# Kernel optimization log

Hardware: AMD Instinct MI355X
Metric: run time of the kernel (lower is better)

The kernel has to match this reference:

```python
"""Hybrid chunk-causal streaming encoder trunk: DEPTH layers, each a single pre-RMSNorm mixer sub-layer with four parallel token mixers (HGRN2, GLA, chunked spatial-gating MLP, RG-LRU). A single combined input projection feeds all four mixers, their Mamba-style SiLU gate paths and the per-branch merge gates. Each branch is projected to D_MODEL, the branches are merged by per-channel sigmoid gates, then one output projection and a residual add. A final RMSNorm follows the last layer.
Input x: (BATCH, SEQ, D_MODEL); output: (BATCH, SEQ, D_MODEL).
"""
import jax, jax.numpy as jnp
from jax import lax
import numpy as np

D_MODEL = 1024
BATCH = 8
SEQ = 4096
DEPTH = 2

CHUNK = 64
BRANCH_W = 512
N_BRANCH = 4
NORM_EPS = 1e-6
SQRT_EPS = 1e-12
HG_HEADS = 4
HG_DK = 128
HG_DV = BRANCH_W // HG_HEADS
GLA_HEADS = 4
GLA_DK = 64
GLA_DV = BRANCH_W // GLA_HEADS
GLA_RANK = 16
GLA_TAU = 16.0
SG_GROUPS = 4
SG_LEN = 128
SG_GW = BRANCH_W // SG_GROUPS
LRU_HEADS = 4
LRU_HD = BRANCH_W // LRU_HEADS
CONV_WIDTH = 4
RG_C = 8.0

IN_SPLITS = (HG_HEADS * HG_DK, HG_HEADS * HG_DK, BRANCH_W, BRANCH_W,
             GLA_HEADS * GLA_DK, GLA_HEADS * GLA_DK, BRANCH_W, BRANCH_W,
             GLA_RANK,
             BRANCH_W, BRANCH_W, BRANCH_W,
             BRANCH_W, BRANCH_W,
             N_BRANCH * D_MODEL)
N_IN = sum(IN_SPLITS)


def rms_norm(x, w):
    xf = x.astype(jnp.float32)
    y = xf * lax.rsqrt(jnp.mean(xf * xf, axis=-1, keepdims=True) + NORM_EPS)
    return (y * w.astype(jnp.float32)).astype(x.dtype)


def head_rms_norm(o, w):
    y = o * lax.rsqrt(jnp.mean(o * o, axis=-1, keepdims=True) + NORM_EPS) * w.astype(jnp.float32)
    return y.reshape(o.shape[0], o.shape[1], -1)


def chunk_gated_linear_attention(q, k, v, log_decay):
    '''o_t = S_t^T q_t with S_t = diag(exp(g_t)) S_{t-1} + k_t v_t^T, per head.
    q, k, log_decay: (B, S, H, K); v: (B, S, H, V). Chunkwise: exact intra-chunk part, carried state between chunks.'''
    bsz, seqlen, nh, dk = q.shape
    dv = v.shape[-1]
    n = seqlen // CHUNK

    def to_chunks(t):
        return t.astype(jnp.float32).reshape(bsz, n, CHUNK, nh, t.shape[-1]).transpose(1, 0, 3, 2, 4)

    qc, kc, vc, gc = to_chunks(q), to_chunks(k), to_chunks(v), to_chunks(log_decay)
    bc = jnp.cumsum(gc, axis=3)
    causal = jnp.tril(jnp.ones((CHUNK, CHUNK), dtype=bool))[:, :, None]
    causal_f = causal.astype(jnp.float32)

    def step(state, inp):
        qi, ki, vi, bi = inp
        diff = bi[:, :, :, None, :] - bi[:, :, None, :, :]
        decay = jnp.exp(jnp.where(causal, diff, 0.0)) * causal_f
        scores = jnp.sum(qi[:, :, :, None, :] * decay * ki[:, :, None, :, :], axis=-1)
        o = (jnp.einsum('bhij,bhjv->bhiv', scores, vi)
             + jnp.einsum('bhik,bhkv->bhiv', qi * jnp.exp(bi), state))
        b_last = bi[:, :, -1:, :]
        state = (jnp.exp(b_last[:, :, 0, :, None]) * state
                 + jnp.einsum('bhjk,bhjv->bhkv', ki * jnp.exp(b_last - bi), vi))
        return state, o

    s0 = jnp.zeros((bsz, nh, dk, dv), jnp.float32)
    _, o = lax.scan(step, s0, (qc, kc, vc, bc))
    return o.transpose(1, 0, 3, 2, 4).reshape(bsz, seqlen, nh, dv)


def hgrn2_branch(q, f_logit, inp, gate, lb, norm_w):
    bsz, seqlen, _ = q.shape
    z = f_logit.astype(jnp.float32).reshape(bsz, seqlen, HG_HEADS, HG_DK)
    lbh = lb.reshape(HG_HEADS, HG_DK)
    forget = lbh + (1.0 - lbh) * jax.nn.sigmoid(z)
    log_f = jnp.log(forget)
    key = (1.0 - lbh) * jax.nn.sigmoid(-z)
    qh = q.reshape(bsz, seqlen, HG_HEADS, HG_DK) * (HG_DK ** -0.5)
    vh = inp.reshape(bsz, seqlen, HG_HEADS, HG_DV)
    o = chunk_gated_linear_attention(qh, key, vh, log_f)
    return head_rms_norm(o, norm_w).astype(q.dtype) * jax.nn.silu(gate)


def gla_branch(q, k, v, gate, lowrank, gk_w, gk_b, norm_w):
    bsz, seqlen, _ = q.shape
    gk = (lowrank @ gk_w + gk_b).astype(jnp.float32)
    log_alpha = (jax.nn.log_sigmoid(gk) / GLA_TAU).reshape(bsz, seqlen, GLA_HEADS, GLA_DK)
    qh = q.reshape(bsz, seqlen, GLA_HEADS, GLA_DK) * (GLA_DK ** -0.5)
    kh = k.reshape(bsz, seqlen, GLA_HEADS, GLA_DK)
    vh = v.reshape(bsz, seqlen, GLA_HEADS, GLA_DV)
    o = chunk_gated_linear_attention(qh, kh, vh, log_alpha)
    return head_rms_norm(o, norm_w).astype(q.dtype) * jax.nn.silu(gate)


def spatial_gating_branch(u, v, gate, ln_w, ln_b, w_s, b_s):
    bsz, seqlen, _ = u.shape
    u = jax.nn.gelu(u, approximate=False)
    v = jax.nn.gelu(v, approximate=False)
    vf = v.astype(jnp.float32)
    mu = jnp.mean(vf, axis=-1, keepdims=True)
    var = jnp.mean(jnp.square(vf - mu), axis=-1, keepdims=True)
    vn = ((vf - mu) * lax.rsqrt(var + NORM_EPS) * ln_w.astype(jnp.float32) + ln_b.astype(jnp.float32)).astype(u.dtype)
    vr = vn.reshape(bsz, seqlen // SG_LEN, SG_LEN, SG_GROUPS, SG_GW)
    blk = jnp.arange(SG_LEN) // CHUNK
    mask = (blk[None, :] <= blk[:, None]).astype(w_s.dtype)
    mixed = jnp.einsum('gij,bnjgc->bnigc', w_s * mask, vr) + b_s.T[None, None, :, :, None]
    return u * mixed.reshape(bsz, seqlen, BRANCH_W) * jax.nn.silu(gate)


def rglru_branch(xr, gate, conv_w, conv_b, w_a, b_a, w_x, b_x, lam):
    bsz, seqlen, _ = xr.shape
    xp = jnp.pad(xr, ((0, 0), (CONV_WIDTH - 1, 0), (0, 0)))
    xc = conv_b
    for tap in range(CONV_WIDTH):
        xc = xc + xp[:, tap:tap + seqlen] * conv_w[tap]
    xh = xc.reshape(bsz, seqlen, LRU_HEADS, LRU_HD)
    r = jax.nn.sigmoid(jnp.einsum('bshi,hij->bshj', xh, w_a).reshape(bsz, seqlen, BRANCH_W) + b_a)
    ig = jax.nn.sigmoid(jnp.einsum('bshi,hij->bshj', xh, w_x).reshape(bsz, seqlen, BRANCH_W) + b_x)
    log_a = -RG_C * r.astype(jnp.float32) * jax.nn.softplus(-lam.astype(jnp.float32))
    a = jnp.exp(log_a)
    bterm = jnp.sqrt(jnp.maximum(-jnp.expm1(2.0 * log_a), SQRT_EPS)) * (ig * xc).astype(jnp.float32)

    def combine(left, right):
        a1, b1 = left
        a2, b2 = right
        return a1 * a2, a2 * b1 + b2

    _, h = lax.associative_scan(combine, (a, bterm), axis=1)
    return h.astype(xr.dtype) * jax.nn.silu(gate)


def setup_inputs(seed: int = 0) -> dict:
    key = jax.random.key(seed)
    ks = jax.random.split(key, 24)
    f32 = jnp.float32
    nrm = lambda k, shape, s: jax.random.normal(k, shape, f32) * s
    u_a = jax.random.uniform(ks[20], (DEPTH, BRANCH_W), f32, 0.9, 0.999)
    sig_l = u_a ** (1.0 / RG_C)
    return {
        'x': jax.random.normal(ks[0], (BATCH, SEQ, D_MODEL), f32),
        'norm_w': 1.0 + nrm(ks[1], (DEPTH, D_MODEL), 0.01),
        'w_in': nrm(ks[2], (DEPTH, D_MODEL, N_IN), D_MODEL ** -0.5),
        'hg_lb_logits': nrm(ks[3], (DEPTH, HG_HEADS * HG_DK), 1.0),
        'hg_norm_w': 1.0 + nrm(ks[4], (DEPTH, HG_DV), 0.01),
        'gla_gk_w': nrm(ks[5], (DEPTH, GLA_RANK, GLA_HEADS * GLA_DK), GLA_RANK ** -0.5),
        'gla_gk_b': nrm(ks[6], (DEPTH, GLA_HEADS * GLA_DK), 0.1),
        'gla_norm_w': 1.0 + nrm(ks[7], (DEPTH, GLA_DV), 0.01),
        'sg_ln_w': 1.0 + nrm(ks[8], (DEPTH, BRANCH_W), 0.01),
        'sg_ln_b': nrm(ks[9], (DEPTH, BRANCH_W), 0.01),
        'sg_w': nrm(ks[10], (DEPTH, SG_GROUPS, SG_LEN, SG_LEN), 0.5 * SG_LEN ** -0.5),
        'sg_b': 1.0 + nrm(ks[11], (DEPTH, SG_GROUPS, SG_LEN), 0.1),
        'lru_conv_w': nrm(ks[12], (DEPTH, CONV_WIDTH, BRANCH_W), CONV_WIDTH ** -0.5),
        'lru_conv_b': nrm(ks[13], (DEPTH, BRANCH_W), 0.01),
        'lru_w_a': nrm(ks[14], (DEPTH, LRU_HEADS, LRU_HD, LRU_HD), LRU_HD ** -0.5),
        'lru_b_a': nrm(ks[15], (DEPTH, BRANCH_W), 0.1),
        'lru_w_x': nrm(ks[16], (DEPTH, LRU_HEADS, LRU_HD, LRU_HD), LRU_HD ** -0.5),
        'lru_b_x': nrm(ks[17], (DEPTH, BRANCH_W), 0.1),
        'lru_lambda': jnp.log(sig_l) - jnp.log1p(-sig_l),
        'w_branch': nrm(ks[18], (DEPTH, N_BRANCH, BRANCH_W, D_MODEL), BRANCH_W ** -0.5),
        'w_out': nrm(ks[19], (DEPTH, D_MODEL, D_MODEL), D_MODEL ** -0.5),
        'final_norm_w': 1.0 + nrm(ks[21], (D_MODEL,), 0.01),
    }


def reference(x, norm_w, w_in, hg_lb_logits, hg_norm_w, gla_gk_w, gla_gk_b, gla_norm_w,
              sg_ln_w, sg_ln_b, sg_w, sg_b, lru_conv_w, lru_conv_b, lru_w_a, lru_b_a,
              lru_w_x, lru_b_x, lru_lambda, w_branch, w_out, final_norm_w):
    bsz, seqlen, _ = x.shape
    p = jax.nn.softmax(hg_lb_logits.astype(jnp.float32), axis=0)
    lower_bounds = jnp.cumsum(p, axis=0) - p[0:1]
    offsets = [int(o) for o in np.cumsum(IN_SPLITS)[:-1]]
    h = x
    for l in range(DEPTH):
        z = rms_norm(h, norm_w[l])
        proj = z @ w_in[l]
        (hq, hf, hi, hg, gq, gk, gv, gg, glr, su, sv, sgt, rx, rg, mg) = jnp.split(proj, offsets, axis=-1)
        y_a = hgrn2_branch(hq, hf, hi, hg, lower_bounds[l], hg_norm_w[l])
        y_b = gla_branch(gq, gk, gv, gg, glr, gla_gk_w[l], gla_gk_b[l], gla_norm_w[l])
        y_c = spatial_gating_branch(su, sv, sgt, sg_ln_w[l], sg_ln_b[l], sg_w[l], sg_b[l])
        y_d = rglru_branch(rx, rg, lru_conv_w[l], lru_conv_b[l], lru_w_a[l], lru_b_a[l],
                           lru_w_x[l], lru_b_x[l], lru_lambda[l])
        gates = jax.nn.sigmoid(mg.reshape(bsz, seqlen, N_BRANCH, D_MODEL))
        branches = (y_a, y_b, y_c, y_d)
        merged = gates[:, :, 0] * (branches[0] @ w_branch[l, 0])
        for bi in range(1, N_BRANCH):
            merged = merged + gates[:, :, bi] * (branches[bi] @ w_branch[l, bi])
        h = h + merged @ w_out[l]
    return rms_norm(h, final_norm_w)
```

## Files before the change

### kernel.hip

```cpp
#include <hip/hip_runtime.h>
#include <hip/hip_cooperative_groups.h>
#include <cstdio>
#include <cstdint>
namespace cg = cooperative_groups;

#define LAS __attribute__((address_space(3)))
typedef unsigned short bf16_t;
typedef short bf16x8 __attribute__((ext_vector_type(8)));
typedef float f32x4 __attribute__((ext_vector_type(4)));
typedef unsigned u32x4 __attribute__((ext_vector_type(4)));
typedef unsigned u32x2 __attribute__((ext_vector_type(2)));

constexpr int DM = 1024, SEQ = 4096, NTOK = 32768, TH = 16384  , NIN = 10256;
constexpr int NP = 7168, NG1 = 6400;
constexpr int C_HG = 0, C_GG = 512, C_SGT = 1024, C_RG = 1536;
constexpr int C_HQ = 2048, C_HF = 2560, C_HI = 3072, C_GQ = 3584, C_GK = 3840, C_GV = 4096, C_GKL = 4608, C_SU = 4864, C_SV = 5376, C_RX = 5888;
constexpr int C_PA = 6400  , C_Z = 6656  ;
constexpr int C_MERGED = 2048;
constexpr int LDS_BYTES = 147456;
constexpr float NORM_EPS = 1e-6f;

constexpr size_t WS_PROJ = 0;
constexpr size_t WS_GATES = WS_PROJ + (size_t)TH * NP * 2;
constexpr size_t WS_W1T = WS_GATES + (size_t)TH * 4096 * 2;
constexpr size_t WS_WMG = WS_W1T + (size_t)2 * NG1 * 1024 * 2;
constexpr size_t WS_WB = WS_WMG + (size_t)2 * 4096 * 1024 * 2;
constexpr size_t WS_WO = WS_WB + (size_t)2 * 1024 * 2048 * 2;
constexpr size_t WS_HB = WS_WO + (size_t)2 * 1024 * 1024 * 2;
constexpr size_t WS_PART = WS_HB + (size_t)TH * 1024 * 2;
constexpr size_t WS_RSTD = WS_PART + (size_t)TH * 1024 * 4;
constexpr size_t WS_ESCA = WS_RSTD + (size_t)TH * 4;
constexpr size_t WS_ESCB = WS_ESCA + (size_t)16 * 64 * 3 * 128 * 4;
constexpr size_t WS_CAR = WS_ESCB + (size_t)16 * 64 * 3 * 64 * 4;
constexpr size_t WS_HIN = WS_CAR + (size_t)4 * 64 * 512 * 2 * 4;
constexpr size_t WS_CTL = WS_HIN + (size_t)4 * 64 * 512 * 4;
constexpr size_t WS_BAR = WS_CTL + 4096;
constexpr size_t WS_END = WS_BAR + 16384;

struct Params { const float* in[22]; float* out; unsigned char* ws; };

__device__ __forceinline__ float bf2f(bf16_t b) { return __uint_as_float(((unsigned)b) << 16); }
typedef __bf16 bf16n2 __attribute__((ext_vector_type(2)));
typedef float f32x2 __attribute__((ext_vector_type(2)));
__device__ __forceinline__ unsigned cvt_pk_bf16(float lo, float hi) { const f32x2 v = {lo, hi}; const bf16n2 b = __builtin_convertvector(v, bf16n2); unsigned r; __builtin_memcpy(&r, &b, 4); return r; }
__device__ __forceinline__ bf16_t f2bf(float f) { return (bf16_t)(cvt_pk_bf16(f, 0.f) & 0xffffu); }
__device__ __forceinline__ float sigm(float x) { return __builtin_amdgcn_rcpf(1.0f + __expf(-x)); }
__device__ __forceinline__ float silu(float x) { return x * sigm(x); }
__device__ __forceinline__ float gelu_erf(float v) {
    const float av = fabsf(v), t = __builtin_amdgcn_rcpf(av * 0.2316418882f + 1.0f);
    float q = t * 0.5307027145f + (-0.7265760135f); q = q * t + 0.7107068705f; q = q * t + (-0.142248368f); q = q * t + 0.127414796f; q = q * t;
    const float e = __builtin_amdgcn_exp2f((v * v) * (-0.72134752044f));
    const float m = v * (q * e);
    return v < 0.f ? m : v - m;
}
__device__ __forceinline__ float wave_sum(float v) {
#pragma unroll
    for (int o = 32; o >= 1; o >>= 1) v += __shfl_xor(v, o);
    return v;
}
__device__ __forceinline__ int opaque_tid() { int t = threadIdx.x; asm volatile("" : "+v"(t)); return t; }
__device__ __forceinline__ int opaque_s(int v) { asm volatile("" : "+s"(v)); return v; }

namespace gm {
constexpr int BM = 256, BK = 64, HALF = 128, HTB = HALF * BK * 2, STAGE_BYTES = 8 * HTB, NXCD = 8, WGM = 8;
// ... 9 lines not shown
    const int nig = WGM * nN, gid = wgid / nig, fm = gid * WGM, gsz = (nM - fm) < WGM ? (nM - fm) : WGM;
    pm = fm + ((wgid % nig) % gsz); pn = (wgid % nig) / gsz;
}
struct StaticOrder {
    const char* Abase; const char* Bbase; size_t tA, tB; int nM, nN, lim, G, c;
    __device__ void init(const void* A, const void* B, int lda, int ldb, int M, int N, int G_, int c_, int lim_ = -1) {
        Abase = (const char*)A; Bbase = (const char*)B; tA = (size_t)BM * lda * 2; tB = (size_t)BM * ldb * 2; nM = M / BM; nN = N / BM; lim = lim_ < 0 ? nM * nN : lim_; G = G_; c = c_; }
    __device__ bool next(int i, Unit& u) const {
        const long L = (long)i * G + c; if (L >= lim) return false;
        tile_map((int)L, nM, nN, u.pm, u.pn); u.aux = 0;
        u.A = Abase + (size_t)u.pm * tA; u.B = Bbase + (size_t)u.pn * tB; return true;
    }
};
struct InProjOrder {
    const char* Abase; const char* B0; const char* B1; size_t tA, tB; int nx, G, c;
    __device__ bool next(int i, Unit& u) const {
        const long L = (long)i * G + c;
        if (L < 1600) { tile_map((int)L, 64, 25, u.pm, u.pn); u.aux = 0; u.B = B0 + (size_t)u.pn * tB; }
        else if (L < 1600 + nx) { tile_map(1024 - nx + (int)(L - 1600), 64, 16, u.pm, u.pn); u.aux = 1; u.B = B1 + (size_t)u.pn * tB; }
        else return false;
        u.A = Abase + (size_t)u.pm * tA; return true;
    }
};
struct BranchOrder {
    const char* Abase; const char* Bbase; size_t tA, tB; int G, c;
    __device__ bool next(int i, Unit& u) const {
        const int tt = c + (i >> 2) * G; if (tt >= 256) return false;
        const int b = i & 3; u.pm = tt >> 2; u.pn = tt & 3; u.aux = b;
        u.A = Abase + (size_t)u.pm * tA + (size_t)b * 1024; u.B = Bbase + (size_t)u.pn * tB + (size_t)b * 1024; return true;
    }
};

template <int ACT> struct EpiRowScaleBf16 {
    static constexpr bool PERM = true;
    bf16_t* O; int ldc; const float* rstd;
    __device__ __forceinline__ void operator()(const f32x4 (&acc)[2][2][4][2], const Unit& u, int wr, int wc, int fr, int fq) const {
        const int row0 = u.pm * BM + wr * 64 + fr, col0 = u.pn * BM + wc * 32 + 8 * fq;
        float rs[2][4];
#pragma unroll
        for (int ai = 0; ai < 2; ++ai)
#pragma unroll
            for (int m = 0; m < 4; ++m) rs[ai][m] = rstd[row0 + ai * HALF + m * 16];
#pragma unroll
        for (int ai = 0; ai < 2; ++ai)
#pragma unroll
            for (int m = 0; m < 4; ++m) { const int row = row0 + ai * HALF + m * 16; bf16_t* rowp = O + (size_t)row * ldc + col0;
#pragma unroll
                for (int bj = 0; bj < 2; ++bj) { f32x4 v0 = acc[ai][bj][m][0] * rs[ai][m], v1 = acc[ai][bj][m][1] * rs[ai][m];
                    if (ACT == 1) {
#pragma unroll
                        for (int j = 0; j < 4; ++j) { v0[j] = sigm(v0[j]); v1[j] = sigm(v1[j]); } }
                    u32x4 w; w.x = cvt_pk_bf16(v0[0], v0[1]); w.y = cvt_pk_bf16(v0[2], v0[3]); w.z = cvt_pk_bf16(v1[0], v1[1]); w.w = cvt_pk_bf16(v1[2], v1[3]);
                    *(u32x4*)(rowp + bj * HALF) = w; } }
    }
};
struct EpiInProj {
    static constexpr bool PERM = true;
    EpiRowScaleBf16<0> e0; EpiRowScaleBf16<1> e1;
    __device__ __forceinline__ void operator()(const f32x4 (&acc)[2][2][4][2], const Unit& u, int wr, int wc, int fr, int fq) const {
        if (u.aux) e1(acc, u, wr, wc, fr, fq); else e0(acc, u, wr, wc, fr, fq); }
};
struct EpiBranch {
    static constexpr bool PERM = true;
    const bf16_t* gates; bf16_t* part; bf16_t* merged; int ldm;
    __device__ __forceinline__ void operator()(const f32x4 (&acc)[2][2][4][2], const Unit& u, int wr, int wc, int fr, int fq) const {
        const int row0 = u.pm * BM + wr * 64 + fr, col0 = u.pn * BM + wc * 32 + 8 * fq; const int b = u.aux;
#pragma unroll
        for (int ai = 0; ai < 2; ++ai) {
            u32x4 g[4][2], pv[4][2];
#pragma unroll
            for (int m = 0; m < 4; ++m) { const int row = row0 + ai * HALF + m * 16;
#pragma unroll
                for (int bj = 0; bj < 2; ++bj) { g[m][bj] = *(const u32x4*)(gates + (size_t)row * 4096 + b * 1024 + col0 + bj * HALF);
                    if (b > 0) pv[m][bj] = *(const u32x4*)(part + (size_t)row * 1024 + col0 + bj * HALF); } }
#pragma unroll
            for (int m = 0; m < 4; ++m) { const int row = row0 + ai * HALF + m * 16;
#pragma unroll
                for (int bj = 0; bj < 2; ++bj) { const u32x4 gg = g[m][bj];
                    f32x4 g0, g1;
                    g0[0] = __uint_as_float(gg.x << 16); g0[1] = __uint_as_float(gg.x & 0xffff0000u); g0[2] = __uint_as_float(gg.y << 16); g0[3] = __uint_as_float(gg.y & 0xffff0000u);
                    g1[0] = __uint_as_float(gg.z << 16); g1[1] = __uint_as_float(gg.z & 0xffff0000u); g1[2] = __uint_as_float(gg.w << 16); g1[3] = __uint_as_float(gg.w & 0xffff0000u);
                    f32x4 v0 = acc[ai][bj][m][0] * g0, v1 = acc[ai][bj][m][1] * g1;
                    if (b > 0) { const u32x4 pp = pv[m][bj];
                        v0[0] += __uint_as_float(pp.x << 16); v0[1] += __uint_as_float(pp.x & 0xffff0000u); v0[2] += __uint_as_float(pp.y << 16); v0[3] += __uint_as_float(pp.y & 0xffff0000u);
                        v1[0] += __uint_as_float(pp.z << 16); v1[1] += __uint_as_float(pp.z & 0xffff0000u); v1[2] += __uint_as_float(pp.w << 16); v1[3] += __uint_as_float(pp.w & 0xffff0000u); }
                    u32x4 w; w.x = cvt_pk_bf16(v0[0], v0[1]); w.y = cvt_pk_bf16(v0[2], v0[3]); w.z = cvt_pk_bf16(v1[0], v1[1]); w.w = cvt_pk_bf16(v1[2], v1[3]);
                    if (b < 3) *(u32x4*)(part + (size_t)row * 1024 + col0 + bj * HALF) = w;
                    else *(u32x4*)(merged + (size_t)row * ldm + col0 + bj * HALF) = w; } }
            asm volatile("" ::: "memory"); }
    }
};
struct EpiResidual {
    static constexpr bool PERM = false;
    const float* src; float* dst;
    __device__ __forceinline__ void operator()(const f32x4 (&acc)[2][2][4][2], const Unit& u, int wr, int wc, int fr, int fq) const {
        const int row0 = u.pm * BM + wr * 64 + fr, col0 = u.pn * BM + wc * 32 + 4 * fq;
#pragma unroll
        for (int ai = 0; ai < 2; ++ai) {
            f32x4 sv[4][2][2];
#pragma unroll
            for (int m = 0; m < 4; ++m) { const size_t off = (size_t)(row0 + ai * HALF + m * 16) * 1024 + col0;
#pragma unroll
                for (int bj = 0; bj < 2; ++bj)
#pragma unroll
                    for (int n = 0; n < 2; ++n) sv[m][bj][n] = *(const f32x4*)(src + off + bj * HALF + n * 16); }
#pragma unroll
            for (int m = 0; m < 4; ++m) { const size_t off = (size_t)(row0 + ai * HALF + m * 16) * 1024 + col0;
#pragma unroll
                for (int bj = 0; bj < 2; ++bj)
#pragma unroll
                    for (int n = 0; n < 2; ++n) *(f32x4*)(dst + off + bj * HALF + n * 16) = sv[m][bj][n] + acc[ai][bj][m][n]; }
            asm volatile("" ::: "memory"); }
    }
};

template <class Epi, class Sched>
__device__ __forceinline__ void gemm_phase(LAS unsigned char* lds, const Sched& S, const Epi& E, const int K, const int lda, const int ldb) {
    const int tid = opaque_tid(), wid = __builtin_amdgcn_readfirstlane(tid >> 6), lane = tid & 63, wr = wid >> 2, wc = wid & 3, fr = lane & 15, fq = lane >> 4;
    const int nt = K / BK;
    unsigned voffA[2], voffB[2];
#pragma unroll
    for (int i = 0; i < 2; ++i) { int R, C; stage_rc(tid * 16 + i * 8192, R, C); const int Rb = Epi::PERM ? ((R & ~31) + perm32(R & 31)) : R;
        voffA[i] = (unsigned)(R * lda + C) * 2u; voffB[i] = (unsigned)(Rb * ldb + C) * 2u; }
    const size_t kstep = (size_t)(BK * 2);
    const size_t hstepA = (size_t)HALF * lda * 2, hstepB = (size_t)HALF * ldb * 2;
    const unsigned ldsw = (unsigned)wid * 1024u;
    const int aoff = lds_byte(wr * 64 + fr, fq * 8), boff = lds_byte(wc * 32 + fr, fq * 8);
#define PG8_SA(b, h) (((b) * 2 + (h)) * HTB)
#define PG8_SB(b, h) ((4 + (b) * 2 + (h)) * HTB)
#define PG8_STAGE(bufoff, gbase, voff) do { _Pragma("unroll") for (int _i = 0; _i < 2; ++_i) \
        __builtin_amdgcn_global_load_lds((const unsigned*)((const char*)(gbase) + (voff)[_i]), (LAS unsigned*)(lds + (bufoff) + ldsw + _i * 8192), 16, 0, 0); } while (0)
#define PG8_LDA(dst, b, h) do { _Pragma("unroll") for (int m = 0; m < 4; ++m) _Pragma("unroll") for (int k = 0; k < 2; ++k) dst[m][k] = *(const LAS bf16x8*)(lds + PG8_SA(b, h) + aoff + m * 2048 + k * 1024); } while (0)
#define PG8_LDB(dst, b, h) do { _Pragma("unroll") for (int n = 0; n < 2; ++n) _Pragma("unroll") for (int k = 0; k < 2; ++k) dst[n][k] = *(const LAS bf16x8*)(lds + PG8_SB(b, h) + boff + n * 2048 + k * 1024); } while (0)
#define PG8_MMA(ai, bj, At, Bt) do { __builtin_amdgcn_s_setprio(1); _Pragma("unroll") for (int m = 0; m < 4; ++m) _Pragma("unroll") for (int n = 0; n < 2; ++n) _Pragma("unroll") for (int k = 0; k < 2; ++k) \
        acc[ai][bj][m][n] = __builtin_amdgcn_mfma_f32_16x16x32_bf16(Bt[n][k], At[m][k], acc[ai][bj][m][n], 0, 0, 0); __builtin_amdgcn_s_setprio(0); } while (0)
#define PG8_WAIT_V(n) asm volatile("s_waitcnt vmcnt(" #n ")" ::: "memory")
#define PG8_WAIT_L(n) asm volatile("s_waitcnt lgkmcnt(" #n ")" ::: "memory")
#define PG8_BAR __builtin_amdgcn_s_barrier()
#define PG8_SCHED __builtin_amdgcn_sched_barrier(0)
    Unit cur, nxt; int ui = 0;
    if (!S.next(0, cur)) return;
    f32x4 acc[2][2][4][2];
#pragma unroll
    for (int a = 0; a < 2; ++a)
// ... 7 lines not shown
    const char* cA = cur.A; const char* cB = cur.B;
    PG8_STAGE(PG8_SB(0, 0), cB, voffB); PG8_STAGE(PG8_SA(0, 0), cA, voffA); PG8_STAGE(PG8_SB(0, 1), cB + hstepB, voffB); PG8_STAGE(PG8_SA(0, 1), cA + hstepA, voffA);
    if (wr == 1) PG8_BAR;
    PG8_WAIT_V(4); PG8_BAR;
    PG8_STAGE(PG8_SB(1, 0), cB + kstep, voffB); PG8_STAGE(PG8_SA(1, 0), cA + kstep, voffA); PG8_STAGE(PG8_SB(1, 1), cB + hstepB + kstep, voffB);
    PG8_WAIT_V(6); PG8_BAR;
    for (;;) {
        const bool has_next = S.next(ui + 1, nxt);
        const char* nA = has_next ? nxt.A : cA; const char* nB = has_next ? nxt.B : cB;
        for (int t = 0; t < nt; t += 2) {
            const bool last = (t == nt - 2);
            const char* a1 = cA + (size_t)(t + 1) * kstep;
            const char* a2 = last ? nA : cA + (size_t)(t + 2) * kstep; const char* b2 = last ? nB : cB + (size_t)(t + 2) * kstep;
            const char* a3 = a2 + kstep; const char* b3 = b2 + kstep;
            PG8_LDB(B0, 0, 0); PG8_SCHED; PG8_LDA(At, 0, 0); PG8_STAGE(PG8_SA(1, 1), a1 + hstepA, voffA);
            PG8_WAIT_L(8); PG8_BAR; PG8_WAIT_L(0); PG8_MMA(0, 0, At, B0); PG8_BAR; PG8_SCHED;
            PG8_LDB(B1, 0, 1); PG8_STAGE(PG8_SB(0, 0), b2, voffB);
            PG8_BAR; PG8_WAIT_L(0); PG8_MMA(0, 1, At, B1); PG8_BAR;
            PG8_LDA(At, 0, 1); PG8_STAGE(PG8_SA(0, 0), a2, voffA);
            PG8_BAR; PG8_WAIT_L(0); PG8_MMA(1, 0, At, B0); PG8_BAR; PG8_SCHED;
            PG8_STAGE(PG8_SB(0, 1), b2 + hstepB, voffB);
            PG8_WAIT_V(6); PG8_BAR; PG8_MMA(1, 1, At, B1); PG8_BAR;
            PG8_LDB(B0, 1, 0); PG8_SCHED; PG8_LDA(At, 1, 0); PG8_STAGE(PG8_SA(0, 1), a2 + hstepA, voffA);
            PG8_WAIT_L(8); PG8_BAR; PG8_WAIT_L(0); PG8_MMA(0, 0, At, B0); PG8_BAR; PG8_SCHED;
            PG8_LDB(B1, 1, 1); PG8_STAGE(PG8_SB(1, 0), b3, voffB);
            PG8_BAR; PG8_WAIT_L(0); PG8_MMA(0, 1, At, B1); PG8_BAR;
            PG8_LDA(At, 1, 1); PG8_STAGE(PG8_SA(1, 0), a3, voffA);
            PG8_BAR; PG8_WAIT_L(0); PG8_MMA(1, 0, At, B0); PG8_BAR; PG8_SCHED;
            PG8_STAGE(PG8_SB(1, 1), b3 + hstepB, voffB);
            PG8_WAIT_V(6); PG8_BAR; PG8_MMA(1, 1, At, B1); PG8_BAR;
        }
        E(acc, cur, wr, wc, fr, fq);
        if (!has_next) break;
#pragma unroll
        for (int a = 0; a < 2; ++a)
#pragma unroll
            for (int b = 0; b < 2; ++b)
#pragma unroll
                for (int m = 0; m < 4; ++m)
#pragma unroll
                    for (int n = 0; n < 2; ++n) acc[a][b][m][n] = (f32x4){0.f, 0.f, 0.f, 0.f};
        cur = nxt; cA = nA; cB = nB; ++ui;
    }
    PG8_WAIT_V(0);
    if (wr == 0) PG8_BAR;
    PG8_BAR;
#undef PG8_SA
#undef PG8_SB
#undef PG8_STAGE
#undef PG8_LDA
#undef PG8_LDB
#undef PG8_MMA
#undef PG8_WAIT_V
#undef PG8_WAIT_L
#undef PG8_BAR
#undef PG8_SCHED
}
}

#define LDS_BAR() do { asm volatile("s_waitcnt lgkmcnt(0)" ::: "memory"); __builtin_amdgcn_s_barrier(); asm volatile("" ::: "memory"); } while (0)
#define MFMA16(a, b, c) __builtin_amdgcn_mfma_f32_16x16x32_bf16((a), (b), (c), 0, 0, 0)

__device__ __forceinline__ int w1_src_col(int n0) {
    if (n0 < 512) return 1536 + n0;
    if (n0 < 1024) return 3072 + (n0 - 512);
    if (n0 < 1536) return 4624 + (n0 - 1024);
    if (n0 < 2048) return 5648 + (n0 - 1536);
    if (n0 < 2560) return 0 + (n0 - 2048);
    if (n0 < 3072) return 512 + (n0 - 2560);
    if (n0 < 3584) return 1024 + (n0 - 3072);
    if (n0 < 3840) return 2048 + (n0 - 3584);
    if (n0 < 4096) return 2304 + (n0 - 3840);
    if (n0 < 4608) return 2560 + (n0 - 4096);
    if (n0 < 4864) return -1;
// ... 35 lines not shown
        LDS_BAR();
#pragma unroll
        for (int gi = 0; gi < GRP; ++gi) { if (base + gi >= NT) break; const int idx = (int)(((long)(base + gi) * 61) % NT);
            const ProTile t = pro_tile(p, idx); LAS float* tile = (LAS float*)(lds + gi * 16896); float v[8];
#pragma unroll
            for (int e = 0; e < 8; ++e) v[e] = tile[(k8 * 8 + e) * 65 + nn];
            u32x4 w; w.x = cvt_pk_bf16(v[0], v[1]); w.y = cvt_pk_bf16(v[2], v[3]); w.z = cvt_pk_bf16(v[4], v[5]); w.w = cvt_pk_bf16(v[6], v[7]);
            *(u32x4*)(t.dst + (size_t)(t.n0 + nn) * t.ldd + t.k0 + k8 * 8) = w; }
        LDS_BAR();
    }
}

__device__ void pre_phase(const float* hsrc, bf16_t* hb, float* rstd, const int G) {
    const int tid = opaque_tid(); const int lane = tid & 63, wv = tid >> 6;
    for (int rr = blockIdx.x * 32 + wv * 4; rr < TH; rr += G * 32)
    for (int r = rr; r < rr + 4; ++r) {
        const float* row = hsrc + (size_t)r * 1024; f32x4 v[4]; float ss = 0.f;
#pragma unroll
        for (int e = 0; e < 4; ++e) { v[e] = *(const f32x4*)(row + e * 256 + lane * 4); ss += v[e][0] * v[e][0] + v[e][1] * v[e][1] + v[e][2] * v[e][2] + v[e][3] * v[e][3]; }
        ss = wave_sum(ss);
        if (lane == 0) rstd[r] = rsqrtf(ss * (1.0f / 1024.0f) + NORM_EPS);
#pragma unroll
        for (int e = 0; e < 4; ++e) { u32x2 w; w.x = cvt_pk_bf16(v[e][0], v[e][1]); w.y = cvt_pk_bf16(v[e][2], v[e][3]); *(u32x2*)(hb + (size_t)r * 1024 + e * 256 + lane * 4) = w; }
    }
}
__device__ void final_phase(float* out, const float* w, const int G) {
    const int tid = opaque_tid(); const int lane = tid & 63, gw = blockIdx.x * 8 + (tid >> 6), nw = G * 8;
    f32x4 wv[4];
#pragma unroll
    for (int e = 0; e < 4; ++e) wv[e] = *(const f32x4*)(w + e * 256 + lane * 4);
    for (int r = gw; r < NTOK; r += nw) {
        float* row = out + (size_t)r * 1024; f32x4 v[4]; float ss = 0.f;
#pragma unroll
        for (int e = 0; e < 4; ++e) { v[e] = *(const f32x4*)(row + e * 256 + lane * 4); ss += v[e][0] * v[e][0] + v[e][1] * v[e][1] + v[e][2] * v[e][2] + v[e][3] * v[e][3]; }
        ss = wave_sum(ss);
        const float rs = rsqrtf(ss * (1.0f / 1024.0f) + NORM_EPS);
#pragma unroll
        for (int e = 0; e < 4; ++e) *(f32x4*)(row + e * 256 + lane * 4) = v[e] * rs * wv[e];
    }
}

constexpr int CA_QT = 0, CA_KT = 17408, CA_CS = 34816;
constexpr int PREP_NCH = 4;
template <int DK, bool GLA>
__device__ void prep_attn(LAS unsigned char* lds, bf16_t* proj, const int bl, const int h, const int c, const int layer, const float* lb_logits, const float* gk_b, float* esc) {
    constexpr int NPQ = 512 / DK, PL = 64 / NPQ, QS = (DK + 8) * 2, KS = DK / 32;
    const int tid = opaque_tid(), lane = tid & 63, w = __builtin_amdgcn_readfirstlane(tid >> 6), fr = lane & 15, fq = lane >> 4;
    const int k = tid % DK, pq = tid / DK;
    const int vj = tid & 127, vq = tid >> 7;
    const int cq = GLA ? (C_GQ + h * 64) : (C_HQ + h * 128), cz = GLA ? (C_GKL + h * 64) : (C_HF + h * 128), ck = C_GK + h * 64;
    const int cv = (GLA ? C_GV : C_HI) + h * 128, cp = (GLA ? C_GKL : C_PA) + h * 64, ckt = GLA ? ck : cz;
    const float scale = GLA ? 0.125f : 0.08838834764831845f;
    float lb = 0.f, gbias = 0.f;
    if (GLA) gbias = gk_b[layer * 256 + h * 64 + k];
    else if (layer == 1) lb = sigm(lb_logits[512 + h * 128 + k] - lb_logits[h * 128 + k]);
    const float oml = 1.0f - lb;
    LAS float* cs = (LAS float*)(lds + CA_CS);
    bf16_t* tbase = proj + ((size_t)bl * SEQ + (size_t)c * 64) * NP;
    const unsigned eoff = (unsigned)(pq * PL) * NP + k, voff = (unsigned)(vq * 16) * NP + vj;
    bf16_t rq[PL], rz[PL], rk[PL], rv[16];
#pragma unroll
    for (int e = 0; e < PL; ++e) { const bf16_t* rp = tbase + e * NP; rq[e] = (rp + cq)[eoff]; rz[e] = (rp + cz)[eoff]; rk[e] = GLA ? (rp + ck)[eoff] : (bf16_t)0; }
#pragma unroll
    for (int e = 0; e < 16; ++e) rv[e] = (tbase + e * NP + cv)[voff];
  for (int cc = 0; cc < PREP_NCH; ++cc) {
    bf16_t* t0 = tbase + (size_t)cc * 64 * NP;
    float bl_[PL], kk[PL], qq[PL]; float run = 0.f;
#pragma unroll
    for (int e = 0; e < PL; ++e) { const float z = bf2f(rz[e]); float lf, key;
// ... 457 lines not shown
            const unsigned og = xb_add(&bar[XB_TOP], 1u);
            const unsigned tg = og / nx;
            if (og + 1u == (tg + 1u) * nx) xb_add(&bar[XB_TOPGEN], 1u);
            else XB_SPIN(xb_ld(&bar[XB_TOPGEN]) == tg, bar);
            __builtin_amdgcn_fence(__ATOMIC_ACQUIRE, "agent");
            xb_add(&bar[XB_XGEN(b.x)], 1u);
            asm volatile("s_waitcnt vmcnt(0)" ::: "memory");
        } else {
            XB_SPIN(xb_ld(&bar[XB_XGEN(b.x)]) == gen, bar);
            __builtin_amdgcn_fence(__ATOMIC_ACQUIRE, "agent");
            asm volatile("s_waitcnt vmcnt(0)" ::: "memory");
        }
    }
    __syncthreads();
}

#define GRID_SYNC() do { asm volatile("s_waitcnt vmcnt(0) lgkmcnt(0)" ::: "memory"); __syncthreads(); grid.sync(); asm volatile("" ::: "memory"); } while (0)
__device__ __forceinline__ int next_unit(unsigned* ctr, LAS unsigned char* lds) {
    LAS int* slot = (LAS int*)(lds + LDS_BYTES - 16);
    if (threadIdx.x == 0) *slot = (int)__hip_atomic_fetch_add(ctr, 1u, __ATOMIC_RELAXED, __HIP_MEMORY_SCOPE_AGENT);
    LDS_BAR();
    const int u = *slot;
    LDS_BAR();
    return __builtin_amdgcn_readfirstlane(u);
}
constexpr int N_CHAIN_BLOCKS = 56;
constexpr int GATES_EARLY = 24;
__global__ void __launch_bounds__(512) mega(Params p) {
    extern __shared__ __attribute__((aligned(16))) unsigned char smem[];
    LAS unsigned char* lds = (LAS unsigned char*)smem;
    cg::grid_group grid = cg::this_grid();
    const int G = gridDim.x;
    unsigned char* ws = p.ws;
    bf16_t* proj = (bf16_t*)(ws + WS_PROJ); bf16_t* gates = (bf16_t*)(ws + WS_GATES); bf16_t* hb = (bf16_t*)(ws + WS_HB);
    bf16_t* part = (bf16_t*)(ws + WS_PART); float* rstd = (float*)(ws + WS_RSTD);
    float* escA = (float*)(ws + WS_ESCA); float* escB = (float*)(ws + WS_ESCB); float* car = (float*)(ws + WS_CAR); float* hin = (float*)(ws + WS_HIN);

    volatile LAS unsigned* xst = (volatile LAS unsigned*)(lds + LDS_BYTES - 32);
    if (threadIdx.x == 0) { xst[0] = 0u; xst[1] = 0u; }
    if (blockIdx.x == 0) { unsigned* ctl = (unsigned*)(ws + WS_CTL);
        for (int i = threadIdx.x; i < (4096 + 16384) / 4; i += 512) __hip_atomic_store(ctl + i, 0u, __ATOMIC_RELAXED, __HIP_MEMORY_SCOPE_AGENT); }
    __syncthreads();
    prologue_phase(p, lds, G);
    pre_phase(p.in[0], (bf16_t*)(ws + WS_HB), (float*)(ws + WS_RSTD), G);
    GRID_SYNC();
    const XcdBarrier xbar = xcd_barrier_post((unsigned*)(ws + WS_BAR), xst);
#undef GRID_SYNC
#define GRID_SYNC() xcd_barrier(xbar)
    for (int layer = 0; layer < 2; ++layer) {
        const bf16_t* W1t = (const bf16_t*)(ws + WS_W1T) + (size_t)layer * NG1 * 1024;
        const bf16_t* Wmg = (const bf16_t*)(ws + WS_WMG) + (size_t)layer * 4096 * 1024;
        const bf16_t* Wb = (const bf16_t*)(ws + WS_WB) + (size_t)layer * 1024 * 2048;
        const bf16_t* Wo = (const bf16_t*)(ws + WS_WO) + (size_t)layer * 1024 * 1024;
        for (int half = 0; half < 2; ++half) {
            const int bid = opaque_s((int)blockIdx.x);
            const float* hsrc = (layer == 0 ? p.in[0] : p.out) + (size_t)half * TH * 1024;
            float* hdst = p.out + (size_t)half * TH * 1024;
            if (layer | half) { pre_phase(hsrc, hb, rstd, G); GRID_SYNC(); }
            { gm::InProjOrder S{(const char*)hb, (const char*)W1t, (const char*)Wmg, (size_t)256 * 1024 * 2, (size_t)256 * 1024 * 2, GATES_EARLY, G, bid};
              gm::EpiInProj E{{proj, NP, rstd}, {gates, 4096, rstd}};
              gm::gemm_phase(lds, S, E, 1024, 1024, 1024); }
            GRID_SYNC();
            { unsigned* ctr = (unsigned*)(ws + WS_CTL) + (layer * 2 + half) * 32;
              for (;;) { const int u = next_unit(ctr, lds); if (u >= 896) break;
                if (u < 128) sg_unit(lds, proj, u * 128, p.in[8] + layer * 512, p.in[9] + layer * 512, p.in[10] + (size_t)layer * 4 * 128 * 128, p.in[11] + layer * 4 * 128);
                else if (u < 384) { const int v = u - 128; const int bl = v >> 6;
                    lru_prep(lds, proj, bl, (v >> 4) & 3, (v & 15) * PREP_NCH, p.in[12] + layer * 4 * 512, p.in[13] + layer * 512, p.in[14] + (size_t)layer * 4 * 128 * 128, p.in[15] + layer * 512,
                             p.in[16] + (size_t)layer * 4 * 128 * 128, p.in[17] + layer * 512, p.in[18] + layer * 512, car + (size_t)bl * 64 * 512 * 2); }
                else if (u < 640) { const int v = u - 384; const int bh = v >> 4, c0 = (v & 15) * PREP_NCH; prep_attn<128, false>(lds, proj, bh >> 2, bh & 3, c0, layer, p.in[3], nullptr, escA + (size_t)(bh * 64 + c0) * 3 * 128); }
                else { const int v = u - 640; const int bh = v >> 4, c0 = (v & 15) * PREP_NCH; prep_attn<64, true>(lds, proj, bh >> 2, bh & 3, c0, layer, nullptr, p.in[6], escB + (size_t)(bh * 64 + c0) * 3 * 64); } } }
            GRID_SYNC();
            if (bid < 32) chain_hg_half(lds, proj, bid >> 3, (bid >> 1) & 3, escA + (size_t)(bid >> 1) * 64 * 3 * 128, (bid & 1) * 64);
            else if (bid < 48) chain_attn<64, true>(lds, proj, (bid - 32) >> 2, (bid - 32) & 3, escB + (size_t)(bid - 32) * 64 * 3 * 64, 0, 8);
            else if (bid < 52) lru_scan(car + (size_t)(bid - 48) * 64 * 512 * 2, hin + (size_t)(bid - 48) * 64 * 512);
            else if (bid >= N_CHAIN_BLOCKS) { gm::StaticOrder S; S.init(hb, Wmg, 1024, 1024, TH, 4096, G - N_CHAIN_BLOCKS, bid - N_CHAIN_BLOCKS, 1024 - GATES_EARLY);
              gm::EpiRowScaleBf16<1> E{gates, 4096, rstd};
              gm::gemm_phase(lds, S, E, 1024, 1024, 1024); }
            GRID_SYNC();
            for (int u = bid; u < 2560; u += G) {
                if (u >= 2304) { sg_post(proj, (u - 2304) * 64); continue; }
                if (u < 1024) { const int bh = u >> 6; post_attn(lds, proj, bh >> 2, bh & 3, u & 63, false, p.in[4] + layer * 128); }
                else if (u < 2048) { const int v = u - 1024; const int bh = v >> 6; post_attn(lds, proj, bh >> 2, bh & 3, v & 63, true, p.in[7] + layer * 128); }
                else { const int v = u - 2048; lru_post(proj, v >> 6, v & 63, hin + (size_t)(v >> 6) * 64 * 512); } }
            GRID_SYNC();
            { gm::BranchOrder S{(const char*)proj, (const char*)Wb, (size_t)256 * NP * 2, (size_t)256 * 2048 * 2, G, bid};
              gm::EpiBranch E{gates, part, proj + C_MERGED, NP};
              gm::gemm_phase(lds, S, E, 512, NP, 2048); }
            GRID_SYNC();
            { gm::StaticOrder S; S.init(proj + C_MERGED, Wo, NP, 1024, TH, 1024, G, bid);
              gm::EpiResidual E{hsrc, hdst};
              gm::gemm_phase(lds, S, E, 1024, NP, 1024); }
            GRID_SYNC();
        }
    }
    final_phase(p.out, p.in[21], G);
}

extern "C" void kernel_launch(void* const* d_in, const int* in_sizes, int n_in, void* d_out, int out_size, void* d_ws, size_t ws_size, hipStream_t stream) {
    static int grid_blocks = 0;
    if (!grid_blocks) {
        if (n_in != 22 || ws_size < WS_END) { fprintf(stderr, "kernel_launch: need 22 inputs and %zu ws bytes (got %d, %zu)\n", (size_t)WS_END, n_in, ws_size); grid_blocks = -1; return; }
        int dev = 0, cus = 0, per_cu = 0;
        hipGetDevice(&dev);
        hipDeviceGetAttribute(&cus, hipDeviceAttributeMultiprocessorCount, dev);
        if (hipFuncSetAttribute((const void*)mega, hipFuncAttributeMaxDynamicSharedMemorySize, LDS_BYTES) != hipSuccess) { fprintf(stderr, "kernel_launch: hipFuncSetAttribute failed\n"); grid_blocks = -1; return; }
        if (hipOccupancyMaxActiveBlocksPerMultiprocessor(&per_cu, (const void*)mega, 512, LDS_BYTES) != hipSuccess || per_cu < 1) { fprintf(stderr, "kernel_launch: occupancy query gave %d\n", per_cu); grid_blocks = -1; return; }
        grid_blocks = cus * per_cu;
        if (grid_blocks < 64) { fprintf(stderr, "kernel_launch: grid %d too small\n", grid_blocks); grid_blocks = -1; return; }
    }
    if (grid_blocks < 0) return;
    Params p{};
    for (int i = 0; i < 22; ++i) p.in[i] = (const float*)d_in[i];
    p.out = (float*)d_out; p.ws = (unsigned char*)d_ws;
    void* args[] = {&p};
    hipError_t e = hipLaunchCooperativeKernel((const void*)mega, dim3(grid_blocks), dim3(512), args, LDS_BYTES, stream);
    if (e != hipSuccess) fprintf(stderr, "cooperative launch failed: %s (grid %d)\n", hipGetErrorString(e), grid_blocks);
}
```

Before: 3.333 ms.

## Quantize merge gates to u8, fuse branch pairs, fuse residual with next-layer norm

Merge gates are now stored as 8-bit sigmoid values instead of bf16, which halves gate traffic. The branch GEMM keeps accumulators across paired branches by rescaling with a gate ratio, so only two of the four branch epilogues touch memory. The layer-0 residual epilogue writes a bf16 hidden state plus partial sum-of-squares, and these feed the layer-1 rstd directly. The loop order is swapped to half-outer, layer-inner so the intermediate residual stays bf16 and pre_phase is skipped. The costs are gate quantization error, a division by a clamped u8 gate (risk of amplification), and a bf16 rather than fp32 residual between layers.

```diff
diff --git a/kernel.hip b/kernel.hip
--- a/kernel.hip
+++ b/kernel.hip
@@ -29,7 +29,7 @@
 constexpr size_t WS_HB = WS_WO + (size_t)2 * 1024 * 1024 * 2;
 constexpr size_t WS_PART = WS_HB + (size_t)TH * 1024 * 2;
 constexpr size_t WS_RSTD = WS_PART + (size_t)TH * 1024 * 4;
-constexpr size_t WS_ESCA = WS_RSTD + (size_t)TH * 4;
+constexpr size_t WS_ESCA = WS_RSTD + (size_t)TH * 20 * 4;
 constexpr size_t WS_ESCB = WS_ESCA + (size_t)16 * 64 * 3 * 128 * 4;
 constexpr size_t WS_CAR = WS_ESCB + (size_t)16 * 64 * 3 * 64 * 4;
 constexpr size_t WS_HIN = WS_CAR + (size_t)4 * 64 * 512 * 2 * 4;
@@ -105,7 +105,7 @@
 };
 
 template <int ACT> struct EpiRowScaleBf16 {
-    static constexpr bool PERM = true;
+    static constexpr bool PERM = true, KEEP = false;
     bf16_t* O; int ldc; const float* rstd;
     __device__ __forceinline__ void operator()(const f32x4 (&acc)[2][2][4][2], const Unit& u, int wr, int wc, int fr, int fq) const {
         const int row0 = u.pm * BM + wr * 64 + fr, col0 = u.pn * BM + wc * 32 + 8 * fq;
@@ -127,45 +127,82 @@
                     *(u32x4*)(rowp + bj * HALF) = w; } }
     }
 };
+struct EpiGateU8 {
+    static constexpr bool PERM = true, KEEP = false;
+    unsigned char* O; int ldc; const float* rstd;
+    __device__ __forceinline__ void operator()(const f32x4 (&acc)[2][2][4][2], const Unit& u, int wr, int wc, int fr, int fq) const {
+        const int row0 = u.pm * BM + wr * 64 + fr, col0 = u.pn * BM + wc * 32 + 8 * fq;
+        float rs[2][4];
+#pragma unroll
+        for (int ai = 0; ai < 2; ++ai)
+#pragma unroll
+            for (int m = 0; m < 4; ++m) rs[ai][m] = rstd[row0 + ai * HALF + m * 16];
+#pragma unroll
+        for (int ai = 0; ai < 2; ++ai)
+#pragma unroll
+            for (int m = 0; m < 4; ++m) { const int row = row0 + ai * HALF + m * 16; unsigned char* rowp = O + (size_t)row * ldc + col0;
+#pragma unroll
+                for (int bj = 0; bj < 2; ++bj) { unsigned q[8];
+#pragma unroll
+                    for (int j = 0; j < 4; ++j) { q[j] = (unsigned)fmaxf(sigm(acc[ai][bj][m][0][j] * rs[ai][m]) * 255.0f + 0.5f, 1.0f); q[4 + j] = (unsigned)fmaxf(sigm(acc[ai][bj][m][1][j] * rs[ai][m]) * 255.0f + 0.5f, 1.0f); }
+                    u32x2 w; w.x = q[0] | (q[1] << 8) | (q[2] << 16) | (q[3] << 24); w.y = q[4] | (q[5] << 8) | (q[6] << 16) | (q[7] << 24);
+                    *(u32x2*)(rowp + bj * HALF) = w; } }
+    }
+};
 struct EpiInProj {
-    static constexpr bool PERM = true;
-    EpiRowScaleBf16<0> e0; EpiRowScaleBf16<1> e1;
+    static constexpr bool PERM = true, KEEP = false;
+    EpiRowScaleBf16<0> e0; EpiGateU8 e1;
     __device__ __forceinline__ void operator()(const f32x4 (&acc)[2][2][4][2], const Unit& u, int wr, int wc, int fr, int fq) const {
         if (u.aux) e1(acc, u, wr, wc, fr, fq); else e0(acc, u, wr, wc, fr, fq); }
 };
+__device__ __forceinline__ void unpack_u8(const u32x2 gg, f32x4& g0, f32x4& g1) { const float k255 = 1.0f / 255.0f;
+    g0[0] = (float)(gg.x & 0xffu) * k255; g0[1] = (float)((gg.x >> 8) & 0xffu) * k255; g0[2] = (float)((gg.x >> 16) & 0xffu) * k255; g0[3] = (float)(gg.x >> 24) * k255;
+    g1[0] = (float)(gg.y & 0xffu) * k255; g1[1] = (float)((gg.y >> 8) & 0xffu) * k255; g1[2] = (float)((gg.y >> 16) & 0xffu) * k255; g1[3] = (float)(gg.y >> 24) * k255; }
 struct EpiBranch {
-    static constexpr bool PERM = true;
-    const bf16_t* gates; bf16_t* part; bf16_t* merged; int ldm;
-    __device__ __forceinline__ void operator()(const f32x4 (&acc)[2][2][4][2], const Unit& u, int wr, int wc, int fr, int fq) const {
+    static constexpr bool PERM = true, KEEP = true;
+    const unsigned char* gates; bf16_t* part; bf16_t* merged; int ldm;
+    __device__ __forceinline__ void operator()(f32x4 (&acc)[2][2][4][2], const Unit& u, int wr, int wc, int fr, int fq) const {
         const int row0 = u.pm * BM + wr * 64 + fr, col0 = u.pn * BM + wc * 32 + 8 * fq; const int b = u.aux;
-#pragma unroll
-        for (int ai = 0; ai < 2; ++ai) {
-            u32x4 g[4][2], pv[4][2];
-#pragma unroll
-            for (int m = 0; m < 4; ++m) { const int row = row0 + ai * HALF + m * 16;
-#pragma unroll
-                for (int bj = 0; bj < 2; ++bj) { g[m][bj] = *(const u32x4*)(gates + (size_t)row * 4096 + b * 1024 + col0 + bj * HALF);
-                    if (b > 0) pv[m][bj] = *(const u32x4*)(part + (size_t)row * 1024 + col0 + bj * HALF); } }
-#pragma unroll
-            for (int m = 0; m < 4; ++m) { const int row = row0 + ai * HALF + m * 16;
-#pragma unroll
-                for (int bj = 0; bj < 2; ++bj) { const u32x4 gg = g[m][bj];
-                    f32x4 g0, g1;
-                    g0[0] = __uint_as_float(gg.x << 16); g0[1] = __uint_as_float(gg.x & 0xffff0000u); g0[2] = __uint_as_float(gg.y << 16); g0[3] = __uint_as_float(gg.y & 0xffff0000u);
-                    g1[0] = __uint_as_float(gg.z << 16); g1[1] = __uint_as_float(gg.z & 0xffff0000u); g1[2] = __uint_as_float(gg.w << 16); g1[3] = __uint_as_float(gg.w & 0xffff0000u);
-                    f32x4 v0 = acc[ai][bj][m][0] * g0, v1 = acc[ai][bj][m][1] * g1;
-                    if (b > 0) { const u32x4 pp = pv[m][bj];
-                        v0[0] += __uint_as_float(pp.x << 16); v0[1] += __uint_as_float(pp.x & 0xffff0000u); v0[2] += __uint_as_float(pp.y << 16); v0[3] += __uint_as_float(pp.y & 0xffff0000u);
-                        v1[0] += __uint_as_float(pp.z << 16); v1[1] += __uint_as_float(pp.z & 0xffff0000u); v1[2] += __uint_as_float(pp.w << 16); v1[3] += __uint_as_float(pp.w & 0xffff0000u); }
-                    u32x4 w; w.x = cvt_pk_bf16(v0[0], v0[1]); w.y = cvt_pk_bf16(v0[2], v0[3]); w.z = cvt_pk_bf16(v1[0], v1[1]); w.w = cvt_pk_bf16(v1[2], v1[3]);
-                    if (b < 3) *(u32x4*)(part + (size_t)row * 1024 + col0 + bj * HALF) = w;
-                    else *(u32x4*)(merged + (size_t)row * ldm + col0 + bj * HALF) = w; } }
-            asm volatile("" ::: "memory"); }
+        if ((b & 1) == 0) {
+#pragma unroll
+            for (int ai = 0; ai < 2; ++ai) { u32x2 ga[4][2], gb[4][2];
+#pragma unroll
+                for (int m = 0; m < 4; ++m) { const unsigned char* gp = gates + (size_t)(row0 + ai * HALF + m * 16) * 4096 + b * 1024 + col0;
+#pragma unroll
+                    for (int bj = 0; bj < 2; ++bj) { ga[m][bj] = *(const u32x2*)(gp + bj * HALF); gb[m][bj] = *(const u32x2*)(gp + 1024 + bj * HALF); } }
+#pragma unroll
+                for (int m = 0; m < 4; ++m)
+#pragma unroll
+                    for (int bj = 0; bj < 2; ++bj) { f32x4 a0, a1, b0, b1; unpack_u8(ga[m][bj], a0, a1); unpack_u8(gb[m][bj], b0, b1);
+#pragma unroll
+                        for (int j = 0; j < 4; ++j) { acc[ai][bj][m][0][j] *= a0[j] * __builtin_amdgcn_rcpf(b0[j]); acc[ai][bj][m][1][j] *= a1[j] * __builtin_amdgcn_rcpf(b1[j]); } }
+                asm volatile("" ::: "memory"); }
+        } else {
+#pragma unroll
+            for (int ai = 0; ai < 2; ++ai) { u32x2 g[4][2]; u32x4 pv[4][2];
+#pragma unroll
+                for (int m = 0; m < 4; ++m) { const int row = row0 + ai * HALF + m * 16;
+#pragma unroll
+                    for (int bj = 0; bj < 2; ++bj) { g[m][bj] = *(const u32x2*)(gates + (size_t)row * 4096 + b * 1024 + col0 + bj * HALF);
+                        if (b == 3) pv[m][bj] = *(const u32x4*)(part + (size_t)row * 1024 + col0 + bj * HALF); } }
+#pragma unroll
+                for (int m = 0; m < 4; ++m) { const int row = row0 + ai * HALF + m * 16;
+#pragma unroll
+                    for (int bj = 0; bj < 2; ++bj) { f32x4 g0, g1; unpack_u8(g[m][bj], g0, g1);
+                        f32x4 v0 = acc[ai][bj][m][0] * g0, v1 = acc[ai][bj][m][1] * g1;
+                        if (b == 3) { const u32x4 pp = pv[m][bj];
+                            v0[0] += __uint_as_float(pp.x << 16); v0[1] += __uint_as_float(pp.x & 0xffff0000u); v0[2] += __uint_as_float(pp.y << 16); v0[3] += __uint_as_float(pp.y & 0xffff0000u);
+                            v1[0] += __uint_as_float(pp.z << 16); v1[1] += __uint_as_float(pp.z & 0xffff0000u); v1[2] += __uint_as_float(pp.w << 16); v1[3] += __uint_as_float(pp.w & 0xffff0000u); }
+                        u32x4 w; w.x = cvt_pk_bf16(v0[0], v0[1]); w.y = cvt_pk_bf16(v0[2], v0[3]); w.z = cvt_pk_bf16(v1[0], v1[1]); w.w = cvt_pk_bf16(v1[2], v1[3]);
+                        if (b == 1) *(u32x4*)(part + (size_t)row * 1024 + col0 + bj * HALF) = w;
+                        else *(u32x4*)(merged + (size_t)row * ldm + col0 + bj * HALF) = w; } }
+                asm volatile("" ::: "memory"); }
+        }
     }
 };
-struct EpiResidual {
-    static constexpr bool PERM = false;
-    const float* src; float* dst;
+struct EpiResidToBf16 {
+    static constexpr bool PERM = false, KEEP = false;
+    const float* src; bf16_t* hbn; float* ssq;
     __device__ __forceinline__ void operator()(const f32x4 (&acc)[2][2][4][2], const Unit& u, int wr, int wc, int fr, int fq) const {
         const int row0 = u.pm * BM + wr * 64 + fr, col0 = u.pn * BM + wc * 32 + 4 * fq;
 #pragma unroll
@@ -178,11 +215,42 @@
 #pragma unroll
                     for (int n = 0; n < 2; ++n) sv[m][bj][n] = *(const f32x4*)(src + off + bj * HALF + n * 16); }
 #pragma unroll
+            for (int m = 0; m < 4; ++m) { const int row = row0 + ai * HALF + m * 16; const size_t off = (size_t)row * 1024 + col0; float q = 0.f;
+#pragma unroll
+                for (int bj = 0; bj < 2; ++bj)
+#pragma unroll
+                    for (int n = 0; n < 2; ++n) { const f32x4 o = sv[m][bj][n] + acc[ai][bj][m][n];
+                        u32x2 w; w.x = cvt_pk_bf16(o[0], o[1]); w.y = cvt_pk_bf16(o[2], o[3]); *(u32x2*)(hbn + off + bj * HALF + n * 16) = w;
+                        const float r0 = __uint_as_float(w.x << 16), r1 = __uint_as_float(w.x & 0xffff0000u), r2 = __uint_as_float(w.y << 16), r3 = __uint_as_float(w.y & 0xffff0000u);
+                        q += (r0 * r0 + r1 * r1) + (r2 * r2 + r3 * r3); }
+                q += __shfl_xor(q, 16); q += __shfl_xor(q, 32);
+                if (fq == 0) ssq[((size_t)u.pn * TH + row) * 4 + wc] = q; }
+            asm volatile("" ::: "memory"); }
+    }
+};
+struct EpiResidFromBf16 {
+    static constexpr bool PERM = false, KEEP = false;
+    const bf16_t* src; float* dst;
+    __device__ __forceinline__ void operator()(const f32x4 (&acc)[2][2][4][2], const Unit& u, int wr, int wc, int fr, int fq) const {
+        const int row0 = u.pm * BM + wr * 64 + fr, col0 = u.pn * BM + wc * 32 + 4 * fq;
+#pragma unroll
+        for (int ai = 0; ai < 2; ++ai) {
+            u32x2 sv[4][2][2];
+#pragma unroll
             for (int m = 0; m < 4; ++m) { const size_t off = (size_t)(row0 + ai * HALF + m * 16) * 1024 + col0;
 #pragma unroll
                 for (int bj = 0; bj < 2; ++bj)
 #pragma unroll
-                    for (int n = 0; n < 2; ++n) *(f32x4*)(dst + off + bj * HALF + n * 16) = sv[m][bj][n] + acc[ai][bj][m][n]; }
+                    for (int n = 0; n < 2; ++n) sv[m][bj][n] = *(const u32x2*)(src + off + bj * HALF + n * 16); }
+#pragma unroll
+            for (int m = 0; m < 4; ++m) { const size_t off = (size_t)(row0 + ai * HALF + m * 16) * 1024 + col0;
+#pragma unroll
+                for (int bj = 0; bj < 2; ++bj)
+#pragma unroll
+                    for (int n = 0; n < 2; ++n) { const u32x2 w = sv[m][bj][n]; f32x4 r;
+                        r[0] = __uint_as_float(w.x << 16); r[1] = __uint_as_float(w.x & 0xffff0000u); r[2] = __uint_as_float(w.y << 16); r[3] = __uint_as_float(w.y & 0xffff0000u);
+                        const f32x4 o = r + acc[ai][bj][m][n]; u32x2 ow; ow.x = cvt_pk_bf16(o[0], o[1]); ow.y = cvt_pk_bf16(o[2], o[3]);
+                        *(u32x2*)((bf16_t*)dst + 2 * (size_t)(row0 + ai * HALF + m * 16) * 1024 + col0 + bj * HALF + n * 16) = ow; } }
             asm volatile("" ::: "memory"); }
     }
 };
@@ -256,6 +324,9 @@
         }
         E(acc, cur, wr, wc, fr, fq);
         if (!has_next) break;
+        bool keep = false;
+        if constexpr (Epi::KEEP) keep = (cur.aux & 1) == 0;
+        if (!keep) {
 #pragma unroll
         for (int a = 0; a < 2; ++a)
 #pragma unroll
@@ -264,6 +335,7 @@
                 for (int m = 0; m < 4; ++m)
 #pragma unroll
                     for (int n = 0; n < 2; ++n) acc[a][b][m][n] = (f32x4){0.f, 0.f, 0.f, 0.f};
+        }
         cur = nxt; cA = nA; cB = nB; ++ui;
     }
     PG8_WAIT_V(0);
@@ -365,9 +437,12 @@
     for (int r = gw; r < NTOK; r += nw) {
         float* row = out + (size_t)r * 1024; f32x4 v[4]; float ss = 0.f;
 #pragma unroll
-        for (int e = 0; e < 4; ++e) { v[e] = *(const f32x4*)(row + e * 256 + lane * 4); ss += v[e][0] * v[e][0] + v[e][1] * v[e][1] + v[e][2] * v[e][2] + v[e][3] * v[e][3]; }
+        for (int e = 0; e < 4; ++e) { const u32x2 hw = *(const u32x2*)((const bf16_t*)row + e * 256 + lane * 4);
+            v[e][0] = __uint_as_float(hw.x << 16); v[e][1] = __uint_as_float(hw.x & 0xffff0000u); v[e][2] = __uint_as_float(hw.y << 16); v[e][3] = __uint_as_float(hw.y & 0xffff0000u);
+            ss += v[e][0] * v[e][0] + v[e][1] * v[e][1] + v[e][2] * v[e][2] + v[e][3] * v[e][3]; }
         ss = wave_sum(ss);
         const float rs = rsqrtf(ss * (1.0f / 1024.0f) + NORM_EPS);
+        asm volatile("s_waitcnt vmcnt(0)" ::: "memory");
 #pragma unroll
         for (int e = 0; e < 4; ++e) *(f32x4*)(row + e * 256 + lane * 4) = v[e] * rs * wv[e];
     }
@@ -891,7 +966,7 @@
     cg::grid_group grid = cg::this_grid();
     const int G = gridDim.x;
     unsigned char* ws = p.ws;
-    bf16_t* proj = (bf16_t*)(ws + WS_PROJ); bf16_t* gates = (bf16_t*)(ws + WS_GATES); bf16_t* hb = (bf16_t*)(ws + WS_HB);
+    bf16_t* proj = (bf16_t*)(ws + WS_PROJ); unsigned char* gates = ws + WS_GATES; bf16_t* hb = (bf16_t*)(ws + WS_HB);
     bf16_t* part = (bf16_t*)(ws + WS_PART); float* rstd = (float*)(ws + WS_RSTD);
     float* escA = (float*)(ws + WS_ESCA); float* escB = (float*)(ws + WS_ESCB); float* car = (float*)(ws + WS_CAR); float* hin = (float*)(ws + WS_HIN);
 
@@ -906,16 +981,22 @@
     const XcdBarrier xbar = xcd_barrier_post((unsigned*)(ws + WS_BAR), xst);
 #undef GRID_SYNC
 #define GRID_SYNC() xcd_barrier(xbar)
-    for (int layer = 0; layer < 2; ++layer) {
-        const bf16_t* W1t = (const bf16_t*)(ws + WS_W1T) + (size_t)layer * NG1 * 1024;
-        const bf16_t* Wmg = (const bf16_t*)(ws + WS_WMG) + (size_t)layer * 4096 * 1024;
-        const bf16_t* Wb = (const bf16_t*)(ws + WS_WB) + (size_t)layer * 1024 * 2048;
-        const bf16_t* Wo = (const bf16_t*)(ws + WS_WO) + (size_t)layer * 1024 * 1024;
-        for (int half = 0; half < 2; ++half) {
+    for (int half = 0; half < 2; ++half) {
+        for (int layer = 0; layer < 2; ++layer) {
+            const bf16_t* W1t = (const bf16_t*)(ws + WS_W1T) + (size_t)layer * NG1 * 1024;
+            const bf16_t* Wmg = (const bf16_t*)(ws + WS_WMG) + (size_t)layer * 4096 * 1024;
+            const bf16_t* Wb = (const bf16_t*)(ws + WS_WB) + (size_t)layer * 1024 * 2048;
+            const bf16_t* Wo = (const bf16_t*)(ws + WS_WO) + (size_t)layer * 1024 * 1024;
             const int bid = opaque_s((int)blockIdx.x);
-            const float* hsrc = (layer == 0 ? p.in[0] : p.out) + (size_t)half * TH * 1024;
+            const float* hsrc = p.in[0] + (size_t)half * TH * 1024;
             float* hdst = p.out + (size_t)half * TH * 1024;
-            if (layer | half) { pre_phase(hsrc, hb, rstd, G); GRID_SYNC(); }
+            if (layer == 0 && half == 1) { pre_phase(hsrc, hb, rstd, G); GRID_SYNC(); }
+            if (layer == 1) {
+                const float* ssq = rstd + TH;
+                for (int r = bid * 512 + (int)threadIdx.x; r < TH; r += G * 512) {
+                    const f32x4 a = *(const f32x4*)(ssq + (size_t)r * 4), b = *(const f32x4*)(ssq + (size_t)(TH + r) * 4), c = *(const f32x4*)(ssq + (size_t)(2 * TH + r) * 4), d = *(const f32x4*)(ssq + (size_t)(3 * TH + r) * 4);
+                    const f32x4 t = (a + b) + (c + d); rstd[r] = rsqrtf(((t[0] + t[1]) + (t[2] + t[3])) * (1.0f / 1024.0f) + NORM_EPS); }
+                GRID_SYNC(); }
             { gm::InProjOrder S{(const char*)hb, (const char*)W1t, (const char*)Wmg, (size_t)256 * 1024 * 2, (size_t)256 * 1024 * 2, GATES_EARLY, G, bid};
               gm::EpiInProj E{{proj, NP, rstd}, {gates, 4096, rstd}};
               gm::gemm_phase(lds, S, E, 1024, 1024, 1024); }
@@ -933,7 +1014,7 @@
             else if (bid < 48) chain_attn<64, true>(lds, proj, (bid - 32) >> 2, (bid - 32) & 3, escB + (size_t)(bid - 32) * 64 * 3 * 64, 0, 8);
             else if (bid < 52) lru_scan(car + (size_t)(bid - 48) * 64 * 512 * 2, hin + (size_t)(bid - 48) * 64 * 512);
             else if (bid >= N_CHAIN_BLOCKS) { gm::StaticOrder S; S.init(hb, Wmg, 1024, 1024, TH, 4096, G - N_CHAIN_BLOCKS, bid - N_CHAIN_BLOCKS, 1024 - GATES_EARLY);
-              gm::EpiRowScaleBf16<1> E{gates, 4096, rstd};
+              gm::EpiGateU8 E{gates, 4096, rstd};
               gm::gemm_phase(lds, S, E, 1024, 1024, 1024); }
             GRID_SYNC();
             for (int u = bid; u < 2560; u += G) {
@@ -947,8 +1028,8 @@
               gm::gemm_phase(lds, S, E, 512, NP, 2048); }
             GRID_SYNC();
             { gm::StaticOrder S; S.init(proj + C_MERGED, Wo, NP, 1024, TH, 1024, G, bid);
-              gm::EpiResidual E{hsrc, hdst};
-              gm::gemm_phase(lds, S, E, 1024, NP, 1024); }
+              if (layer == 0) { gm::EpiResidToBf16 E{hsrc, hb, rstd + TH}; gm::gemm_phase(lds, S, E, 1024, NP, 1024); }
+              else { gm::EpiResidFromBf16 E{hb, hdst}; gm::gemm_phase(lds, S, E, 1024, NP, 1024); } }
             GRID_SYNC();
         }
     }
```

Result: faster. 3.147 ms (-5.6%).
